# Performance work log

Measured on AMD Instinct MI355X. Metric: run time of the kernel, lower is better.

## Reference

```python
import math
import jax
import jax.numpy as jnp
from jax import lax
import numpy as np

D_MODEL = 2048
BATCH = 1
SEQ = 8192
DEPTH = 4

N_MEM = 256
Q_BLOCK = 128
RMS_EPS = 1e-6
NEG_INF = -1e30
MAX_POS_OFFSET = 1024

S5_WIDTH = 1024
S5_GROUP = 16
S5_GROUPS = S5_WIDTH // S5_GROUP
S5_STATE = 64
S5_DT_MIN = 1e-3
S5_DT_MAX = 1e-1

FOX_HEADS = 8
FOX_HEAD_DIM = 128
FOX_WIDTH = FOX_HEADS * FOX_HEAD_DIM
FOX_FORGET_BIAS = 2.0

MEM_HEADS = 4
MEM_HEAD_DIM = 128
MEM_WIDTH = MEM_HEADS * MEM_HEAD_DIM

MLA_HEADS = 8
MLA_Q_RANK = 512
MLA_KV_RANK = 512
MLA_NOPE = 128
MLA_ROPE = 64
MLA_V = 128
MLA_WIDTH = MLA_HEADS * MLA_V
ROPE_THETA = 10000.0

NSA_HEADS = 8
NSA_KV_GROUPS = 2
NSA_HEAD_DIM = 128
NSA_WIDTH = NSA_HEADS * NSA_HEAD_DIM
NSA_KV = NSA_KV_GROUPS * NSA_HEAD_DIM
NSA_CMP_LEN = 32
NSA_CMP_STRIDE = 16
NSA_CMP_HIDDEN = 256
NSA_SLC_BLOCK = 64
NSA_SLC_TOPK = 16
NSA_WINDOW = 512
FORCE_SCORE = 1e6

T5_BUCKETS = 32
T5_MAX_DIST = 1024

N_EVEN = (DEPTH + 1) // 2
N_ODD = DEPTH // 2
EVEN_SPLITS = (S5_WIDTH, S5_WIDTH, FOX_WIDTH, FOX_WIDTH, FOX_WIDTH, FOX_HEADS, FOX_WIDTH, MEM_WIDTH, MEM_WIDTH)
ODD_SPLITS = (MLA_Q_RANK, MLA_KV_RANK, MLA_ROPE, MLA_WIDTH, NSA_WIDTH, NSA_KV, NSA_KV, NSA_KV, NSA_KV, NSA_KV, NSA_KV, 3 * NSA_HEADS, NSA_WIDTH, MEM_WIDTH, MEM_WIDTH)
EVEN_IN = sum(EVEN_SPLITS)
ODD_IN = sum(ODD_SPLITS)
MIX_WIDTH = S5_WIDTH + FOX_WIDTH + MEM_WIDTH


def rms_norm(x, g):
    xf = x.astype(jnp.float32)
    y = xf * lax.rsqrt(jnp.mean(xf * xf, axis=-1, keepdims=True) + RMS_EPS)
    return (y * g.astype(jnp.float32)).astype(x.dtype)


def split_cols(h, sizes):
    return jnp.split(h, np.cumsum(sizes)[:-1].tolist(), axis=-1)


def rope(x, positions):
    half = x.shape[-1] // 2
    inv_freq = ROPE_THETA ** (-jnp.arange(half, dtype=jnp.float32) / half)
    ang = positions.astype(jnp.float32)[..., None] * inv_freq
    cos = jnp.cos(ang)[:, :, None, :]
    sin = jnp.sin(ang)[:, :, None, :]
    x1 = x[..., :half].astype(jnp.float32)
    x2 = x[..., half:].astype(jnp.float32)
    return jnp.concatenate([x1 * cos - x2 * sin, x1 * sin + x2 * cos], axis=-1).astype(x.dtype)


def t5_bucket(dist):
    n = jnp.maximum(dist, 0)
    max_exact = T5_BUCKETS // 2
    log_ratio = jnp.log(jnp.maximum(n, 1).astype(jnp.float32) / max_exact) / math.log(T5_MAX_DIST / max_exact)
    large = jnp.minimum(max_exact + (log_ratio * (T5_BUCKETS - max_exact)).astype(jnp.int32), T5_BUCKETS - 1)
    return jnp.where(n < max_exact, n, large)


def causal_block_attention(q, k, v, scale, log_decay=None):
    B_, L, H, _ = q.shape
    nblk = L // Q_BLOCK
    k_idx = jnp.arange(L)
    qb = q.reshape(B_, nblk, Q_BLOCK, H, -1).swapaxes(0, 1)
    cb = None if log_decay is None else log_decay.reshape(B_, nblk, Q_BLOCK, H).swapaxes(0, 1)
    ck = None if log_decay is None else log_decay.transpose(0, 2, 1)[:, :, None, :]

    def one_block(args):
        qi, ci, blk = args
        s = jnp.einsum('bqhd,bkhd->bhqk', qi, k, preferred_element_type=jnp.float32) * scale
        if ci is not None:
            s = s + ci.transpose(0, 2, 1)[..., None] - ck
        t = blk * Q_BLOCK + jnp.arange(Q_BLOCK)
        s = jnp.where(k_idx[None, :] <= t[:, None], s, NEG_INF)
        p = jax.nn.softmax(s, axis=-1)
        return jnp.einsum('bhqk,bkhd->bqhd', p.astype(v.dtype), v)

    o = lax.map(one_block, (qb, cb, jnp.arange(nblk)))
    return o.swapaxes(0, 1).reshape(B_, L, H, v.shape[-1])


def memory_attention(q, mem_kv):
    B_, L, _ = q.shape
    M = mem_kv.shape[1]
    qh = q.reshape(B_, L, MEM_HEADS, MEM_HEAD_DIM)
    km, vm = jnp.split(mem_kv, 2, axis=-1)
    km = km.reshape(B_, M, MEM_HEADS, MEM_HEAD_DIM)
    vm = vm.reshape(B_, M, MEM_HEADS, MEM_HEAD_DIM)
    s = jnp.einsum('blhd,bmhd->bhlm', qh, km, preferred_element_type=jnp.float32) * MEM_HEAD_DIM ** -0.5
    p = jax.nn.softmax(s, axis=-1)
    return jnp.einsum('bhlm,bmhd->blhd', p.astype(vm.dtype), vm).reshape(B_, L, MEM_WIDTH)


def s5_mixer(u, lam_re, lam_im, log_dt, b_re, b_im, c_re, c_im, d_skip, w_glu):
    f32 = jnp.float32
    B_, L, _ = u.shape
    uf = u.astype(f32).reshape(B_, L, S5_GROUPS, S5_GROUP)
    dt = jnp.exp(log_dt.astype(f32))[:, None]
    lr = lam_re.astype(f32)
    li = lam_im.astype(f32)
    mag = jnp.exp(lr * dt)
    ab_re = mag * jnp.cos(li * dt)
    ab_im = mag * jnp.sin(li * dt)
    den = lr * lr + li * li
    nr = ab_re - 1.0
    f_re = (nr * lr + ab_im * li) / den
    f_im = (ab_im * lr - nr * li) / den
    br = b_re.astype(f32)
    bim = b_im.astype(f32)
    bb_re = f_re[..., None] * br - f_im[..., None] * bim
    bb_im = f_re[..., None] * bim + f_im[..., None] * br
    bu_re = jnp.einsum('gpc,blgc->blgp', bb_re, uf)
    bu_im = jnp.einsum('gpc,blgc->blgp', bb_im, uf)
    a_re = jnp.broadcast_to(ab_re, bu_re.shape)
    a_im = jnp.broadcast_to(ab_im, bu_im.shape)

    def combine(e1, e2):
        a1r, a1i, b1r, b1i = e1
        a2r, a2i, b2r, b2i = e2
        return (a2r * a1r - a2i * a1i, a2r * a1i + a2i * a1r,
                a2r * b1r - a2i * b1i + b2r, a2r * b1i + a2i * b1r + b2i)

    _, _, xr, xi = lax.associative_scan(combine, (a_re, a_im, bu_re, bu_im), axis=1)
    y = (jnp.einsum('gcp,blgp->blgc', c_re.astype(f32), xr)
         - jnp.einsum('gcp,blgp->blgc', c_im.astype(f32), xi)
         + d_skip.astype(f32) * uf).reshape(B_, L, S5_WIDTH)
    z = jax.nn.gelu(y)
    z = z * jax.nn.sigmoid(z @ w_glu.astype(f32))
    return z.astype(u.dtype)


def mla_attention(c_q, c_kv, k_rope, positions, g_cq, g_ckv, w_uq, w_ukv):
    B_, L, _ = c_q.shape
    q = (rms_norm(c_q, g_cq) @ w_uq).reshape(B_, L, MLA_HEADS, MLA_NOPE + MLA_ROPE)
    q = jnp.concatenate([q[..., :MLA_NOPE], rope(q[..., MLA_NOPE:], positions)], axis=-1)
    kv = (rms_norm(c_kv, g_ckv) @ w_ukv).reshape(B_, L, MLA_HEADS, MLA_NOPE + MLA_V)
    kr = rope(k_rope[:, :, None, :], positions)
    k = jnp.concatenate([kv[..., :MLA_NOPE], jnp.broadcast_to(kr, (B_, L, MLA_HEADS, MLA_ROPE))], axis=-1)
    v = kv[..., MLA_NOPE:]
    o = causal_block_attention(q, k, v, (MLA_NOPE + MLA_ROPE) ** -0.5)
    return o.reshape(B_, L, MLA_WIDTH)


def nsa_attention(q, k_cmp, v_cmp, k_slc, v_slc, k_win, v_win, gate_logits, positions, t5_table, cmp_pe, cmp_w1, cmp_w2):
    f32 = jnp.float32
    B_, L, _ = q.shape
    G = NSA_KV_GROUPS
    R = NSA_HEADS // NSA_KV_GROUPS
    dh = NSA_HEAD_DIM
    scale = dh ** -0.5
    nblk = L // Q_BLOCK
    qh = q.reshape(B_, L, G, R, dh)
    k_cmp, v_cmp, k_slc, v_slc, k_win, v_win = [t.reshape(B_, L, G, dh) for t in (k_cmp, v_cmp, k_slc, v_slc, k_win, v_win)]
    gates = jax.nn.sigmoid(gate_logits.astype(f32)).reshape(B_, L, G, R, 3)

    n_cmp = (L - NSA_CMP_LEN) // NSA_CMP_STRIDE + 1
    cmp_idx = np.arange(n_cmp)[:, None] * NSA_CMP_STRIDE + np.arange(NSA_CMP_LEN)[None, :]

    def compress(t, pe, w1, w2):
        blocks = t[:, cmp_idx] + pe[None, None, :, None, :]
        blocks = blocks.transpose(0, 1, 3, 2, 4).reshape(B_, n_cmp, G, NSA_CMP_LEN * dh)
        return jax.nn.gelu(blocks @ w1) @ w2

    kc = compress(k_cmp, cmp_pe[0], cmp_w1[0], cmp_w2[0])
    vc = compress(v_cmp, cmp_pe[1], cmp_w1[1], cmp_w2[1])
    cmp_end = cmp_idx[:, -1]
    cmp_end_j = jnp.asarray(cmp_end)
    pos_cmp = positions[:, cmp_end]

    n_slc = L // NSA_SLC_BLOCK
    n_top = min(NSA_SLC_TOPK, n_slc)
    cs = np.arange(n_cmp) * NSA_CMP_STRIDE
    ss = np.arange(n_slc) * NSA_SLC_BLOCK
    ov = np.clip(np.minimum(cs[:, None] + NSA_CMP_LEN, ss[None, :] + NSA_SLC_BLOCK) - np.maximum(cs[:, None], ss[None, :]), 0, None) / NSA_CMP_LEN
    overlap = jnp.asarray(ov, jnp.float32)
    k_slc_g = k_slc.transpose(0, 2, 1, 3)
    v_slc_g = v_slc.transpose(0, 2, 1, 3)

    k_win_p = jnp.pad(k_win, ((0, 0), (NSA_WINDOW, 0), (0, 0), (0, 0)))
    v_win_p = jnp.pad(v_win, ((0, 0), (NSA_WINDOW, 0), (0, 0), (0, 0)))
# ... rest of the reference not shown
```

## Files before the change

### kernel.hip

```cpp
#include <hip/hip_runtime.h>
#include <hip/hip_cooperative_groups.h>
#include <cstdio>
#include <cstdint>
namespace cg = cooperative_groups;

typedef unsigned short bf16;
typedef short bf16x8 __attribute__((ext_vector_type(8)));
typedef float f32x16 __attribute__((ext_vector_type(16)));
typedef float f32x4 __attribute__((ext_vector_type(4)));
typedef __bf16 bf2v __attribute__((ext_vector_type(2)));
typedef float f2v __attribute__((ext_vector_type(2)));

#define DI __device__ __forceinline__
#define MFMA32(a, b, c) __builtin_amdgcn_mfma_f32_32x32x16_bf16((a), (b), (c), 0, 0, 0)

#ifndef LB2
#define LB2 2
#endif
#ifndef REP_PH
#define REP_PH -1
#endif
#ifndef PHM
#define PHM 1023
#endif
// ... 3 lines not shown

constexpr int L = 8192;
constexpr int DM = 2048;
constexpr int NPE = 7296;
constexpr int NPO = 6784;
constexpr int EVEN_IN = 7176;
constexpr int ODD_IN = 6744;
constexpr int MIXW = 2560;
constexpr float LOG2E = 1.4426950408889634f;
constexpr float NEG = -1e30f;
constexpr float EPS = 1e-6f;

constexpr size_t MB = 1024 * 1024;
constexpr size_t WS_WIN = 0;
constexpr size_t WS_WOUT = WS_WIN + 30 * MB;
constexpr size_t WS_WMEM = WS_WOUT + 10 * MB;
constexpr size_t WS_WMISC = WS_WMEM + 4 * MB;
constexpr size_t WS_XN = WS_WMISC + 8 * MB;
constexpr size_t WS_MEMN = WS_XN + 32 * MB;
constexpr size_t WS_P = WS_MEMN + 1 * MB;
constexpr size_t WS_MIXED = WS_P + 114 * MB;
constexpr size_t WS_MEMK = WS_MIXED + 40 * MB;
constexpr size_t WS_MEMVT = WS_MEMK + 256 * 1024;
constexpr size_t WS_ROPEC = WS_MEMVT + 256 * 1024;
constexpr size_t WS_ROPES = WS_ROPEC + 1 * MB;
constexpr size_t WS_FLOG = WS_ROPES + 1 * MB;
constexpr size_t WS_CUML = WS_FLOG + 1 * MB;
constexpr size_t WS_CT = WS_CUML + 256 * 1024;
constexpr size_t WS_S5P = WS_CT + 4096;
constexpr size_t WS_S5E = WS_S5P + 1 * MB;
constexpr size_t WS_CMPB = WS_S5E + 2 * MB;
constexpr size_t WS_CTR = WS_CMPB + 64 * 1024;
constexpr size_t WS_BAR = WS_CTR + 4096;
constexpr size_t WS_VAR = WS_BAR + 16384;
constexpr size_t WS_Z = WS_VAR;
constexpr size_t WS_VTFOX = WS_Z + 16 * MB;
constexpr size_t WS_QMLA = WS_VAR;
constexpr size_t WS_KMLA = WS_QMLA + 24 * MB;
constexpr size_t WS_VTMLA = WS_KMLA + 16 * MB;
constexpr size_t WS_VTSLC = WS_VTMLA + 16 * MB;
constexpr size_t WS_VTWIN = WS_VTSLC + 4 * MB;
constexpr size_t WS_HID = WS_VTWIN + 4 * MB;
constexpr size_t WS_KC = WS_HID + 1 * MB;
constexpr size_t WS_VCT = WS_KC + 256 * 1024;
constexpr size_t WS_NSAO = WS_VCT + 256 * 1024;
constexpr size_t WS_END = WS_NSAO + 32 * MB;
constexpr size_t WM_GLU = 0;
constexpr size_t WM_UQ = 0;
constexpr size_t WM_UKV = WM_UQ + 1536 * 512 * 2;
constexpr size_t WM_W1 = WM_UKV + 2048 * 512 * 2;
constexpr size_t WM_W2 = WM_W1 + 2 * 256 * 4096 * 2;

constexpr int SM_EXTRA = 73728;
constexpr int SM_TOTAL = 73728 + 1024;

struct Params {
  const float *x, *mem;
  const int* pos;
  const float *norm_g, *mem_norm_g, *final_norm_g, *t5, *w_out, *mem_w_kv, *even_w_in, *lam_re, *lam_im, *log_dt,
      *b_re, *b_im, *c_re, *c_im, *s5_d, *w_glu, *fox_b_f, *odd_w_in, *g_cq, *g_ckv, *w_uq, *w_ukv, *cmp_pe,
      *cmp_w1, *cmp_w2;
  float* out;
  char* ws;
};

DI unsigned pack2(float a, float b) {
  f2v v = {a, b};
// ... 184 lines not shown
};

template <class AF, class Epi>
DI void gemm_tile(AF af, const bf16* __restrict__ Bt, int ldb, int K, char* smem, Epi epi) {
  const int tid = otid(), lane = tid & 63, w = tid >> 6, r = lane & 31, h = lane >> 5;
  const int wm = w >> 1, wn = w & 1;
  bf16* As = (bf16*)smem;
  bf16* Bs = As + 2 * 128 * 72;
  f32x16 acc[2][2];
#pragma unroll
  for (int a = 0; a < 2; ++a)
#pragma unroll
    for (int b = 0; b < 2; ++b)
#pragma unroll
      for (int i = 0; i < 16; ++i) acc[a][b][i] = 0.f;
  uint4 ra0_0, ra0_1, ra0_2, ra0_3, rb0_0, rb0_1, rb0_2, rb0_3, ra1_0, ra1_1, ra1_2, ra1_3, rb1_0, rb1_1, rb1_2, rb1_3;
#define LD1(S, I, K0)                                                                  \
  {                                                                                    \
    int c = tl + 256 * I;                                                              \
    int row = c >> 3, kc = (c & 7) * 8;                                                \
    ra##S##_##I = *(const uint4*)af(row, (K0) + kc);                                   \
    rb##S##_##I = *(const uint4*)(Bt + (size_t)row * ldb + (K0) + kc);                 \
  }
#define ST1(S, I, BUF)                                                                 \
  {                                                                                    \
    int c = tid + 256 * I;                                                             \
    int row = c >> 3, kc = (c & 7) * 8;                                                \
    *(uint4*)(As + (BUF) * 9216 + row * 72 + kc) = ra##S##_##I;                        \
    *(uint4*)(Bs + (BUF) * 9216 + row * 72 + kc) = rb##S##_##I;                        \
  }
#define GLOAD(S, K0) { const int tl = otid(); LD1(S, 0, K0) LD1(S, 1, K0) LD1(S, 2, K0) LD1(S, 3, K0) }
#define SSTORE(S, BUF) { ST1(S, 0, BUF) ST1(S, 1, BUF) ST1(S, 2, BUF) ST1(S, 3, BUF) }
  auto compute = [&](int buf) {
    const bf16* a_ = As + buf * 9216;
    const bf16* b_ = Bs + buf * 9216;
#pragma unroll
    for (int ks = 0; ks < 4; ++ks) {
      bf16x8 fa[2], fb[2];
#pragma unroll
      for (int mb = 0; mb < 2; ++mb) fa[mb] = *(const bf16x8*)(a_ + (wm * 64 + mb * 32 + r) * 72 + ks * 16 + h * 8);
#pragma unroll
      for (int nb = 0; nb < 2; ++nb) fb[nb] = *(const bf16x8*)(b_ + (wn * 64 + nb * 32 + r) * 72 + ks * 16 + h * 8);
#pragma unroll
      for (int mb = 0; mb < 2; ++mb)
#pragma unroll
        for (int nb = 0; nb < 2; ++nb) acc[mb][nb] = MFMA32(fa[mb], fb[nb], acc[mb][nb]);
    }
  };
  __syncthreads();
  const int nk = K >> 6;
  GLOAD(0, 0);
  SSTORE(0, 0);
  GLOAD(0, 64);
  __syncthreads();
  for (int kt = 0; kt < nk; kt += 2) {
    if (kt + 2 < nk) GLOAD(1, (kt + 2) * 64);
    compute(0);
    SSTORE(0, 1);
    __syncthreads();
    if (kt + 3 < nk) GLOAD(0, (kt + 3) * 64);
    compute(1);
    if (kt + 2 < nk) SSTORE(1, 0);
    __syncthreads();
  }
#undef GLOAD
#undef SSTORE
#undef LD1
#undef ST1
  float* Cs = (float*)smem;
#pragma unroll
  for (int mb = 0; mb < 2; ++mb)
#pragma unroll
    for (int nb = 0; nb < 2; ++nb)
#pragma unroll
      for (int i = 0; i < 16; ++i)
        Cs[(wm * 64 + mb * 32 + crow(i, h)) * 132 + wn * 64 + nb * 32 + r] = acc[mb][nb][i];
  __syncthreads();
  epi(Cs);
}

DI void tile_map(int t, int ntn, int& tm, int& tn) {
  const int per = 8 * ntn;
  const int grp = t / per, rem = t - grp * per;
  tm = grp * 8 + (rem & 7);
  tn = rem >> 3;
}
template <class F>
DI void epi_rows(const float* Cs, F f) {
  const int tid = otid();
#pragma unroll
  for (int j = 0; j < 8; ++j) {
    int c = tid + 256 * j;
    int row = c >> 4, cc = (c & 15) * 8;
    float v[8];
    float4 a = *(const float4*)(Cs + row * 132 + cc);
    float4 b = *(const float4*)(Cs + row * 132 + cc + 4);
    v[0] = a.x; v[1] = a.y; v[2] = a.z; v[3] = a.w; v[4] = b.x; v[5] = b.y; v[6] = b.z; v[7] = b.w;
    f(row, cc, v);
  }
}
template <class F>
DI void epi_cols(const float* Cs, F f) {
  const int tid = otid();
#pragma unroll
  for (int j = 0; j < 8; ++j) {
    int c = tid + 256 * j;
    int col = c & 127, r8 = (c >> 7) * 8;
    float v[8];
#pragma unroll
    for (int e = 0; e < 8; ++e) v[e] = Cs[(r8 + e) * 132 + col];
    f(col, r8, v);
  }
}
// ... 48 lines not shown
    for (int i = 0; i < 16; ++i) s[kb][i] = 0.f;
#pragma unroll
    for (int ks = 0; ks < DK / 16; ++ks) {
      bf16x8 a = *(const bf16x8*)(Ks + (kb * 32 + r) * (DK + 8) + ks * 16 + h * 8);
      s[kb] = MFMA32(a, qf[ks], s[kb]);
    }
  }
  float mx = m;
#pragma unroll
  for (int kb = 0; kb < 2; ++kb)
#pragma unroll
    for (int i = 0; i < 16; ++i) {
      int kl = kb * 32 + crow(i, h);
      float v = sf(s[kb][i], kl, auxs[kl]);
      s[kb][i] = v;
      mx = fmaxf(mx, v);
    }
  mx = fmaxf(mx, __shfl_xor(mx, 32));
  float alpha = ex2(m - mx);
  m = mx;
  float psum = 0.f;
#pragma unroll
  for (int kb = 0; kb < 2; ++kb)
#pragma unroll
    for (int i = 0; i < 16; ++i) {
      float pv = ex2(s[kb][i] - mx);
      s[kb][i] = pv;
      psum += pv;
    }
  l = l * alpha + psum;
  ph(0, s[0]);
  ph(1, s[1]);
  if (PV) {
#pragma unroll
    for (int d = 0; d < 4; ++d)
#pragma unroll
      for (int i = 0; i < 16; ++i) o[d][i] *= alpha;
#pragma unroll
    for (int st = 0; st < 4; ++st) {
      const int kb = st >> 1, s2 = st & 1;
      uint4 pu;
      pu.x = pack2(s[kb][8 * s2 + 0], s[kb][8 * s2 + 1]);
      pu.y = pack2(s[kb][8 * s2 + 2], s[kb][8 * s2 + 3]);
      pu.z = pack2(s[kb][8 * s2 + 4], s[kb][8 * s2 + 5]);
      pu.w = pack2(s[kb][8 * s2 + 6], s[kb][8 * s2 + 7]);
      bf16x8 pf = __builtin_bit_cast(bf16x8, pu);
#pragma unroll
      for (int d = 0; d < 4; ++d) {
        const bf16* vp = Vs + (d * 32 + r) * 68 + st * 16 + 4 * h;
        uint2 lo = *(const uint2*)vp;
        uint2 hi = *(const uint2*)(vp + 8);
        uint4 vu = make_uint4(lo.x, lo.y, hi.x, hi.y);
        bf16x8 vf = __builtin_bit_cast(bf16x8, vu);
        o[d] = MFMA32(vf, pf, o[d]);
      }
    }
  }
}

struct NoHook { DI void operator()(int, const f32x16&) const {} };

template <int DK, bool PV, bool PF, class Ctx>
DI void attn_run(const bf16x8 (&qf)[DK / 16], f32x16 (&o)[4], float& m, float& l, const bf16* K1, int ldk1,
                 const bf16* K2, int ldk2, const bf16* Vt, int ldv, int first, Ctx& ctx, char* smem) {
  const int tid = otid();
  int tcur = first;
  if (tcur < 0) return;
  constexpr int CPR = DK / 8;
  constexpr int NKC = DK / 32;
  uint4 rk0, rk1, rk2, rk3, rk4 = make_uint4(0, 0, 0, 0), rk5 = make_uint4(0, 0, 0, 0), rv[4];
// ... 18 lines not shown
    if (NKC > 4) { rk4 = ldk(4, key0); rk5 = ldk(5, key0); }
    const int tl = otid();
#pragma unroll
    for (int i = 0; i < 4; ++i) {
      int c = tl + 256 * i;
      int d = c >> 3, cc = c & 7;
      rv[i] = *(const uint4*)(Vt + (size_t)d * ldv + key0 + cc * 8);
    }
    raux = (tid < 64) ? ctx.aux(key0 + tid) : 0.f;
  };
  auto sstore = [&]() {
    stk(0, rk0); stk(1, rk1); stk(2, rk2); stk(3, rk3);
    if (NKC > 4) { stk(4, rk4); stk(5, rk5); }
#pragma unroll
    for (int i = 0; i < 4; ++i) {
      int c = tid + 256 * i;
      int d = c >> 3, cc = c & 7;
      uint2* dst = (uint2*)(Vs + d * 68 + cc * 8);
      dst[0] = make_uint2(rv[i].x, rv[i].y);
      dst[1] = make_uint2(rv[i].z, rv[i].w);
    }
    if (tid < 64) ((float*)(smem + AT_AUX))[tid] = raux;
  };
  if (PF) gload(tcur * 64);
  while (tcur >= 0) {
    __syncthreads();
    if (!PF) gload(tcur * 64);
    sstore();
    __syncthreads();
    int tnext = ctx.next(tcur);
    if (PF && tnext >= 0) gload(tnext * 64);
    if (!ctx.skip(tcur)) {
      const int tc = tcur;
      attn_tile<DK, PV>(qf, o, m, l, smem,
                        [&](float s, int kl, float ax) { return ctx.score(s, tc * 64 + kl, ax, tc); },
                        [&](int kb, const f32x16& pt) { ctx.hook(kb, pt, tc); });
    }
    tcur = tnext;
  }
}

template <int DK>
DI void load_q(bf16x8 (&qf)[DK / 16], const bf16* qrow, int h) {
#pragma unroll
  for (int ks = 0; ks < DK / 16; ++ks) qf[ks] = *(const bf16x8*)(qrow + ks * 16 + h * 8);
}
DI void zero_o(f32x16 (&o)[4]) {
#pragma unroll
  for (int d = 0; d < 4; ++d)
#pragma unroll
    for (int i = 0; i < 16; ++i) o[d][i] = 0.f;
}

struct CtxCausal {
  int tq, q0w, last; float sc;
  DI int next(int t) const { return t + 1 <= last ? t + 1 : -1; }
  DI float aux(int) const { return 0.f; }
  DI bool skip(int t) const { return t * 64 > q0w + 31; }
  DI float score(float s, int key, float, int) const { return key <= tq ? s * sc : NEG; }
  DI void hook(int, const f32x16&, int) const {}
};
struct CtxFox {
  int tq, q0w, last; float sc, cq; const float* cuml; const float* cpre;
  DI int next(int t) const { return t + 1 <= last ? t + 1 : -1; }
  DI float aux(int key) const { return cuml[key] + cpre[key >> 7]; }
  DI bool skip(int t) const { return t * 64 > q0w + 31; }
  DI float score(float s, int key, float ax, int) const { return key <= tq ? s * sc + (cq - ax) * LOG2E : NEG; }
  DI void hook(int, const f32x16&, int) const {}
};
struct CtxMem {
  float sc;
  DI int next(int t) const { return t + 1 < 4 ? t + 1 : -1; }
  DI float aux(int) const { return 0.f; }
  DI bool skip(int) const { return false; }
  DI float score(float s, int, float, int) const { return s * sc; }
  DI void hook(int, const f32x16&, int) const {}
};

DI void store_out_A(const f32x16 (&o)[4], float inv_l, const bf16* grow, bf16* orow, int h) {
#pragma unroll
  for (int d = 0; d < 4; ++d)
#pragma unroll
    for (int i4 = 0; i4 < 4; ++i4) {
      int dv0 = d * 32 + 8 * i4 + 4 * h;
      uint2 gu = *(const uint2*)(grow + dv0);
      float g0 = bflo(gu.x), g1 = bfhi(gu.x), g2 = bflo(gu.y), g3 = bfhi(gu.y);
      uint2 ou;
      ou.x = pack2(o[d][4 * i4 + 0] * inv_l * silu(g0), o[d][4 * i4 + 1] * inv_l * silu(g1));
      ou.y = pack2(o[d][4 * i4 + 2] * inv_l * silu(g2), o[d][4 * i4 + 3] * inv_l * silu(g3));
      *(uint2*)(orow + dv0) = ou;
    }
}

        struct CtxCmp {
          int tq, posq, last; float sc; const float* lutr; const int* pos; float invl; float* imp; int ql; bool p2;
          DI int next(int t) const { return t + 1 <= last ? t + 1 : -1; }
          DI float aux(int key) const { int n = key < 511 ? key : 510; return __int_as_float(pos[16 * n + 31]); }
          DI bool skip(int) const { return false; }
          DI float score(float s, int key, float ax, int) const {
            bool valid = (16 * key + 31 <= tq) && key < 511;
            int d = posq - __float_as_int(ax);
            d = d < 0 ? 0 : (d > 799 ? 799 : d);
            return valid ? s * sc + lutr[d] : NEG;
          }
          DI void hook(int kb, const f32x16& pt, int tc) const {
            if (!p2) return;
            const int lane = otid() & 63, h = lane >> 5, r = lane & 31;
#pragma unroll
            for (int gq = 0; gq < 4; ++gq) {
              float p3 = 0.5f * pt[4 * gq + 3];
              float vm = (pt[4 * gq] + pt[4 * gq + 1] + pt[4 * gq + 2] + p3) * invl;
              float vs = p3 * invl;
              vm += __shfl_xor(vm, 8); vm += __shfl_xor(vm, 16);
              vs += __shfl_xor(vs, 8); vs += __shfl_xor(vs, 16);
              int j = tc * 16 + kb * 8 + 2 * gq + h;
              if (r < 8) { atomicAdd(&imp[ql * 132 + j], vm); atomicAdd(&imp[ql * 132 + j + 1], vs); }
            }
          }
        };
struct CtxSlc {
  int tq, posq; float sc; const float* lutr; const int* pos; unsigned long long ulo, uhi, mlo, mhi;
  DI bool inu(int j) const {
    unsigned long long a = (ulo >> (j & 63)) & (j < 64 ? 1ull : 0ull);
    unsigned long long b = (uhi >> (j & 63)) & (j >= 64 ? 1ull : 0ull);
    return (a | b) != 0ull;
  }
  DI bool mine(int j) const {
    unsigned long long a = (mlo >> (j & 63)) & (j < 64 ? 1ull : 0ull);
    unsigned long long b = (mhi >> (j & 63)) & (j >= 64 ? 1ull : 0ull);
    return (a | b) != 0ull;
  }
  DI int next(int t) const { for (int j = t + 1; j < 128; ++j) if (inu(j)) return j; return -1; }
  DI float aux(int key) const { return __int_as_float(pos[key]); }
  DI bool skip(int) const { return false; }
  DI float score(float s, int key, float ax, int t) const {
    bool valid = mine(t) && key <= tq;
    int d = posq - __float_as_int(ax);
    d = d < 0 ? 0 : (d > 799 ? 799 : d);
    return valid ? s * sc + lutr[d] : NEG;
  }
  DI void hook(int, const f32x16&, int) const {}
};
struct CtxWin {
  int tq, posq, last; float sc; const float* lutr; const int* pos;
  DI int next(int t) const { return t + 1 <= last ? t + 1 : -1; }
  DI float aux(int key) const { return __int_as_float(pos[key]); }
  DI bool skip(int) const { return false; }
  DI float score(float s, int key, float ax, int) const {
    bool valid = key <= tq && (tq - key) < 512;
    int d = posq - __float_as_int(ax);
    d = d < 0 ? 0 : (d > 799 ? 799 : d);
    return valid ? s * sc + lutr[d] : NEG;
  }
  DI void hook(int, const f32x16&, int) const {}
};

#define XB_TMO      128
#define XB_XCNT(j)  (256  + 64 * (j))
#define XB_XSUB(j)  (1280 + 64 * (j))
#define XB_XGEN(j)  (2304 + 64 * (j))
#define XB_TOP      3328
#define XB_TOPGEN   3392
#define XCD_BAR_WORDS 3456
#define XB_SPIN_CAP (1u << 18)
#define LAS __attribute__((address_space(3)))

__device__ __forceinline__ unsigned xb_ld(unsigned* p)              { return __hip_atomic_load(p, __ATOMIC_RELAXED, __HIP_MEMORY_SCOPE_AGENT); }
__device__ __forceinline__ unsigned xb_add(unsigned* p, unsigned v) { return __hip_atomic_fetch_add(p, v, __ATOMIC_RELAXED, __HIP_MEMORY_SCOPE_AGENT); }
__device__ __forceinline__ unsigned xb_xcc_id() { return (unsigned)__builtin_amdgcn_s_getreg((3 << 11) | 20) & 0xFu; }
#define XB_SPIN(cond, bar) do { unsigned _sp = 0; while (cond) { __builtin_amdgcn_s_sleep(1); \
    if ((++_sp & 255u) == 0u) { if (xb_ld(&(bar)[XB_TMO])) break; if (_sp > XB_SPIN_CAP) { atomicAdd(&(bar)[XB_TMO], 1u); break; } } } } while (0)

struct XcdBarrier {
    unsigned* bar; unsigned x;
    volatile LAS unsigned* st;
};

__device__ __forceinline__ XcdBarrier xcd_barrier_post(unsigned* bar, volatile LAS unsigned* st) {
    XcdBarrier b; b.bar = bar; b.x = xb_xcc_id(); b.st = st;
    if (threadIdx.x == 0) (void)xb_add(&bar[XB_XCNT(b.x)], 1u);
    return b;
}
__device__ __forceinline__ void xcd_barrier_complete(unsigned* bar, unsigned x, unsigned& nloc, unsigned& nx) {
    const unsigned G = gridDim.x * gridDim.y * gridDim.z;
    unsigned sum, cnt, mine, sp = 0u;
    for (;;) {
// ... 49 lines not shown
  for (int ph = ph_lo; ph <= ph_hi; ++ph) {
    if (ph > ph_lo) {
      if (ph == ph_lo + 1) cg::this_grid().sync();
      else xcd_barrier(xbar);
    }
    const int nrep = (ph == REP_PH) ? 2 : 1;
    for (int rep = 0; rep < nrep; ++rep) {
    if (rep) cg::this_grid().sync();
    const int tid = otid(), lane = tid & 63, w = tid >> 6, r = lane & 31, h = lane >> 5;
    const int vb = (bid & 7) * (nb >> 3) + (bid >> 3);
    char* ws = p.ws + (tid - (int)threadIdx.x);
    bf16* XN = (bf16*)(ws + WS_XN);
    bf16* P = (bf16*)(ws + WS_P);
    bf16* MIXED = (bf16*)(ws + WS_MIXED);
    float* ROPEC = (float*)(ws + WS_ROPEC);
    float* ROPES = (float*)(ws + WS_ROPES);
    float* hbuf = p.out;
    int* CTR = (int*)(ws + WS_CTR);
    auto fetch_task = [&](int* ctr) {
      __syncthreads();
      if (tid == 0) s_task = atomicAdd(ctr, 1);
      __syncthreads();
      return s_task;
    };
    const int layer = ph == 0 ? 0 : (ph - 1) / 6;
    const int sub = ph == 0 ? -1 : (ph - 1) % 6;
    const bool even = (layer & 1) == 0;
    const int li = layer >> 1;
    const int NP = even ? NPE : NPO;

    if ((PHM & 1) && (ph == 0 || sub == 5)) {
      if (ph == 0) {
        if (bid == 0 && tid < 64) CTR[tid] = 0;
        for (int i = bid * 256 + tid; i < L * 32; i += nb * 256) {
          int t = i >> 5, f = i & 31;
          float inv = powf(10000.f, -(float)f / 32.f);
          float ang = (float)p.pos[t] * inv;
          ROPEC[i] = cosf(ang);
          ROPES[i] = sinf(ang);
        }
        for (int row = bid * 4 + w; row < 256; row += nb * 4)
          norm_row_bf16(p.mem + (size_t)row * DM, p.mem_norm_g, (bf16*)(ws + WS_MEMN) + (size_t)row * DM, lane);
      }
      const int nl = ph == 0 ? 0 : layer + 1;
      if (nl < 4) {
        const float* src = ph == 0 ? p.x : hbuf;
        for (int row = bid * 4 + w; row < L; row += nb * 4)
          norm_row_bf16(src + (size_t)row * DM, p.norm_g + nl * DM, XN + (size_t)row * DM, lane);
      } else {
        for (int row = bid * 4 + w; row < L; row += nb * 4) norm_row_f32(hbuf + (size_t)row * DM, p.final_norm_g, lane);
      }
    }
    if ((PHM & 2) && (ph == 0 || sub == 4)) {
      const int nl = ph == 0 ? 0 : layer + 1;
      if (nl < 4) {
        const bool ne = (nl & 1) == 0;
        const int nli = nl >> 1;
        const int s0 = ne ? SET_IN_EVEN : SET_IN_ODD, s2 = ne ? SET_MISC_EVEN : SET_MISC_ODD;
        const int c0 = cvt_set_count(p, s0, nli), c1 = cvt_set_count(p, SET_MEM, nl), c2 = cvt_set_count(p, s2, nli);
        const int cx = ne ? 16 : 32;
        for (int t = bid; t < c0 + c1 + c2 + cx; t += nb) {
          if (t < c0) cvt_set_task(p, s0, nli, t, smem);
          else if (t < c0 + c1) cvt_set_task(p, SET_MEM, nl, t - c0, smem);
          else if (t < c0 + c1 + c2) cvt_set_task(p, s2, nli, t - c0 - c1, smem);
          else {
            int e = t - c0 - c1 - c2;
// ... 7 lines not shown
              float abr = mag * cosf(lim * dt), abi = mag * sinf(lim * dt);
              float den = lr * lr + lim * lim;
              float nr = abr - 1.f;
              float fre = (nr * lr + abi * lim) / den;
              float fim = (abi * lr - nr * lim) / den;
              S5P[gp] = abr;
              S5P[4096 + gp] = abi;
              float ar = abr, ai = abi;
#pragma unroll
              for (int q = 0; q < 7; ++q) { float nr2 = ar * ar - ai * ai; ai = 2.f * ar * ai; ar = nr2; }
              S5P[8192 + gp] = ar;
              S5P[12288 + gp] = ai;
              const float* br = p.b_re + (size_t)nli * 65536 + gp * 16;
              const float* bi = p.b_im + (size_t)nli * 65536 + gp * 16;
#pragma unroll
              for (int c = 0; c < 16; ++c) {
                S5P[16384 + gp * 16 + c] = fre * br[c] - fim * bi[c];
                S5P[16384 + 65536 + gp * 16 + c] = fre * bi[c] + fim * br[c];
              }
            } else {
              int which = e >> 4, part = e & 15;
              const float* pe = p.cmp_pe + (size_t)(nli * 2 + which) * 4096 + part * 256;
              const float* w1 = p.cmp_w1 + ((size_t)(nli * 2 + which) * 4096 + part * 256) * 256 + tid;
              float acc = 0.f;
#pragma unroll 8
              for (int k = 0; k < 256; ++k) acc += pe[k] * w1[(size_t)k * 256];
              ((float*)(ws + WS_CMPB))[(which * 16 + part) * 256 + tid] = acc;
            }
          }
        }
      }
    }
    if ((PHM & 4) && sub == 0) {
      const int ntn = NP / 128;
      const int n_in = 64 * ntn;
      const bf16* Win = (const bf16*)(ws + WS_WIN);
      for (int t = vb; t < n_in + 16; t += nb) {
        if (t < n_in) {
          int tm, tn;
          tile_map(t, ntn, tm, tn);
          const int m0 = tm * 128, n0 = tn * 128;
          ALin af{XN + (size_t)m0 * DM, DM};
          if (even) {
            gemm_tile(af, Win + (size_t)n0 * DM, DM, DM, smem, [&](const float* Cs) {
              if (n0 >= 4096 && n0 < 5120) {
                bf16* VT = (bf16*)(ws + WS_VTFOX);
                epi_cols(Cs, [&](int col, int r8, const float* v) {
                  *(uint4*)(VT + (size_t)(n0 - 4096 + col) * L + m0 + r8) = pack8(v);
                });
              } else if (n0 == 7168) {
                float* FL = (float*)(ws + WS_FLOG);
                for (int i = tid; i < 128 * 8; i += 256) {
                  int row = i >> 3, c = i & 7;
                  FL[(size_t)(m0 + row) * 8 + c] = Cs[row * 132 + c];
                }
              } else {
                epi_rows(Cs, [&](int row, int cc, const float* v) {
                  *(uint4*)(P + (size_t)(m0 + row) * NPE + n0 + cc) = pack8(v);
                });
              }
            });
          } else {
            gemm_tile(af, Win + (size_t)n0 * DM, DM, DM, smem, [&](const float* Cs) {
              if (n0 == 3840 || n0 == 3968 || n0 == 4352 || n0 == 4480) {
                bf16* VT = (n0 < 4096) ? (bf16*)(ws + WS_VTSLC) + (size_t)(n0 - 3840) * L
                                       : (bf16*)(ws + WS_VTWIN) + (size_t)(n0 - 4352) * L;
                epi_cols(Cs, [&](int col, int r8, const float* v) {
                  *(uint4*)(VT + (size_t)col * L + m0 + r8) = pack8(v);
                });
              } else if (n0 == 6656) {
                epi_rope(Cs, 0, m0, ROPEC, ROPES, 1.f, [&](int row, int cl, const float* v) {
                  *(uint4*)(P + (size_t)(m0 + row) * NPO + 6656 + cl) = pack8(v);
                });
                float* GT = (float*)(ws + WS_FLOG);
                for (int i = tid; i < 128 * 24; i += 256) {
                  int row = i / 24, c = i % 24;
                  GT[(size_t)(m0 + row) * 24 + c] = Cs[row * 132 + 64 + c];
                }
              } else {
                epi_rows(Cs, [&](int row, int cc, const float* v) {
                  *(uint4*)(P + (size_t)(m0 + row) * NPO + n0 + cc) = pack8(v);
                });
              }
            });
          }
        } else {
          const int t2 = t - n_in;
          const int m0 = (t2 >> 3) * 128, n0 = (t2 & 7) * 128;
          ALin af{(const bf16*)(ws + WS_MEMN) + (size_t)m0 * DM, DM};
          gemm_tile(af, (const bf16*)(ws + WS_WMEM) + (size_t)n0 * DM, DM, DM, smem, [&](const float* Cs) {
            if (n0 < 512) {
              bf16* MK = (bf16*)(ws + WS_MEMK);
              epi_rows(Cs, [&](int row, int cc, const float* v) {
                *(uint4*)(MK + (size_t)(m0 + row) * 512 + n0 + cc) = pack8(v);
              });
            } else {
// ... 444 lines not shown
          const int nfree = 16 - nforced;
          const float a0 = ip[j0], a1 = ip[j1];
          int r0 = 0, r1 = 0;
          for (int jj = 0; jj <= cur; ++jj) {
            bool fj = (jj == 0) || (jj == cur) || (jj == cur - 1);
            if (fj) continue;
            float vj = ip[jj];
            r0 += (vj > a0 || (vj == a0 && jj < j0)) ? 1 : 0;
            r1 += (vj > a1 || (vj == a1 && jj < j1)) ? 1 : 0;
          }
          bool s0 = v0 && (f0 || r0 < nfree);
          bool s1 = v1 && (f1 || r1 < nfree);
          unsigned long long b0 = __ballot(s0), b1 = __ballot(s1);
          if (lane == 0) {
            sel[qq * 4 + 0] = (unsigned)b0; sel[qq * 4 + 1] = (unsigned)(b0 >> 32);
            sel[qq * 4 + 2] = (unsigned)b1; sel[qq * 4 + 3] = (unsigned)(b1 >> 32);
          }
        }
        __syncthreads();
        unsigned un0, un1, un2, un3;
        {
          un0 = sel[r * 4 + 0]; un1 = sel[r * 4 + 1]; un2 = sel[r * 4 + 2]; un3 = sel[r * 4 + 3];
#pragma unroll
          for (int of = 1; of < 32; of <<= 1) {
            un0 |= __shfl_xor(un0, of); un1 |= __shfl_xor(un1, of); un2 |= __shfl_xor(un2, of); un3 |= __shfl_xor(un3, of);
          }
          un0 = __builtin_amdgcn_readfirstlane(un0); un1 = __builtin_amdgcn_readfirstlane(un1);
          un2 = __builtin_amdgcn_readfirstlane(un2); un3 = __builtin_amdgcn_readfirstlane(un3);
        }
        {
          CtxSlc cs{tq, posq, sc, lutr, pos, (unsigned long long)un0 | ((unsigned long long)un1 << 32),
                    (unsigned long long)un2 | ((unsigned long long)un3 << 32),
                    (unsigned long long)sel[ql * 4] | ((unsigned long long)sel[ql * 4 + 1] << 32),
                    (unsigned long long)sel[ql * 4 + 2] | ((unsigned long long)sel[ql * 4 + 3] << 32)};
          zero_o(o);
          m = NEG; l = 0.f;
          attn_run<128, true, false>(qf, o, m, l, P + 3584 + g * 128, NPO, nullptr, 0,
                              (const bf16*)(ws + WS_VTSLC) + (size_t)g * 128 * L, L, 0, cs, smem);
          lt = l + __shfl_xor(l, 32);
          float gs = sigm(GT[(size_t)tq * 24 + head * 3 + 1]) / lt;
#pragma unroll
          for (int d = 0; d < 4; ++d)
#pragma unroll
            for (int i4 = 0; i4 < 4; ++i4) {
              int dv0 = d * 32 + 8 * i4 + 4 * h;
              float4 v = *(float4*)(orow + dv0);
              v.x += o[d][4 * i4] * gs; v.y += o[d][4 * i4 + 1] * gs; v.z += o[d][4 * i4 + 2] * gs; v.w += o[d][4 * i4 + 3] * gs;
              *(float4*)(orow + dv0) = v;
            }
        }
        {
          const int kfirst = q0 - 511 > 0 ? (q0 - 511) >> 6 : 0;
          CtxWin cwn{tq, posq, (q0 + 31) >> 6, sc, lutr, pos};
          zero_o(o);
          m = NEG; l = 0.f;
          attn_run<128, true, false>(qf, o, m, l, P + 4096 + g * 128, NPO, nullptr, 0,
                              (const bf16*)(ws + WS_VTWIN) + (size_t)g * 128 * L, L, kfirst, cwn, smem);
          lt = l + __shfl_xor(l, 32);
          float gs = sigm(GT[(size_t)tq * 24 + head * 3 + 2]) / lt;
          const bf16* grow = P + (size_t)tq * NPO + 4608 + head * 128;
          bf16* mrow = MIXED + (size_t)tq * MIXW + 1024 + head * 128;
#pragma unroll
          for (int d = 0; d < 4; ++d)
#pragma unroll
            for (int i4 = 0; i4 < 4; ++i4) {
              int dv0 = d * 32 + 8 * i4 + 4 * h;
              float4 v = *(float4*)(orow + dv0);
              v.x += o[d][4 * i4] * gs; v.y += o[d][4 * i4 + 1] * gs; v.z += o[d][4 * i4 + 2] * gs; v.w += o[d][4 * i4 + 3] * gs;
              uint2 gu = *(const uint2*)(grow + dv0);
              uint2 ou;
              ou.x = pack2(v.x * silu(bflo(gu.x)), v.y * silu(bfhi(gu.x)));
              ou.y = pack2(v.z * silu(bflo(gu.y)), v.w * silu(bfhi(gu.y)));
              *(uint2*)(mrow + dv0) = ou;
            }
        }
      }
    }
    if ((PHM & 512) && sub == 4) {
      const float* hin = layer == 0 ? p.x : hbuf;
      for (int t = vb; t < 64 * 16; t += nb) {
        int tm, tn;
        tile_map(t, 16, tm, tn);
        const int m0 = tm * 128, n0 = tn * 128;
        ALin af{MIXED + (size_t)m0 * MIXW, MIXW};
        gemm_tile(af, (const bf16*)(ws + WS_WOUT) + (size_t)n0 * MIXW, MIXW, MIXW, smem, [&](const float* Cs) {
          const int tid2 = otid();
#pragma unroll
          for (int j = 0; j < 16; ++j) {
            int c = tid2 + 256 * j;
            int row = c >> 5, cc = (c & 31) * 4;
            float4 a = *(const float4*)(Cs + row * 132 + cc);
            float4 hv = *(const float4*)(hin + (size_t)(m0 + row) * DM + n0 + cc);
            hv.x += a.x; hv.y += a.y; hv.z += a.z; hv.w += a.w;
            *(float4*)(hbuf + (size_t)(m0 + row) * DM + n0 + cc) = hv;
          }
        });
      }
    }
    }
  }
}

extern "C" void kernel_launch(void* const* d_in, const int* in_sizes, int n_in, void* d_out, int out_size, void* d_ws,
                              size_t ws_size, hipStream_t stream) {
  Params p{};
  p.x = (const float*)d_in[0]; p.mem = (const float*)d_in[1]; p.pos = (const int*)d_in[2];
  p.norm_g = (const float*)d_in[3]; p.mem_norm_g = (const float*)d_in[4]; p.final_norm_g = (const float*)d_in[5];
  p.t5 = (const float*)d_in[6]; p.w_out = (const float*)d_in[7]; p.mem_w_kv = (const float*)d_in[8];
  p.even_w_in = (const float*)d_in[9]; p.lam_re = (const float*)d_in[10]; p.lam_im = (const float*)d_in[11];
  p.log_dt = (const float*)d_in[12]; p.b_re = (const float*)d_in[13]; p.b_im = (const float*)d_in[14];
  p.c_re = (const float*)d_in[15]; p.c_im = (const float*)d_in[16]; p.s5_d = (const float*)d_in[17];
  p.w_glu = (const float*)d_in[18]; p.fox_b_f = (const float*)d_in[19]; p.odd_w_in = (const float*)d_in[20];
  p.g_cq = (const float*)d_in[21]; p.g_ckv = (const float*)d_in[22]; p.w_uq = (const float*)d_in[23];
  p.w_ukv = (const float*)d_in[24]; p.cmp_pe = (const float*)d_in[25]; p.cmp_w1 = (const float*)d_in[26];
  p.cmp_w2 = (const float*)d_in[27];
  p.out = (float*)d_out; p.ws = (char*)d_ws;
  if (ws_size < WS_END) fprintf(stderr, "workspace too small: %zu < %zu\n", ws_size, (size_t)WS_END);
  static int grid_blocks = 0;
// ... 24 lines not shown
```

Before: 6.119 ms.

## Widen GEMM tiles to 128x256, causal fast path, skip idle alpha rescale

The input projection and output projection now use a new 128x256 GEMM tile routine that writes its two 128-column halves out through the existing epilogue. This roughly doubles A-tile reuse, at the cost of more registers and a single-buffered shared-memory pipeline. The old GEMM compute loop is rewritten with explicit fragment loads and sched barriers. Causal and FoX attention tiles lying fully below the diagonal take a score path without the mask. The output rescale is skipped when the running max is unchanged, and selection attention skips tiles that no lane selected. A per-block position-max table is computed for a selection fast path, but that path is disabled (HAS_FAST false).

```diff
diff --git a/kernel.hip b/kernel.hip
--- a/kernel.hip
+++ b/kernel.hip
@@ -59,7 +59,8 @@
 constexpr size_t WS_CMPB = WS_S5E + 2 * MB;
 constexpr size_t WS_CTR = WS_CMPB + 64 * 1024;
 constexpr size_t WS_BAR = WS_CTR + 4096;
-constexpr size_t WS_VAR = WS_BAR + 16384;
+constexpr size_t WS_POSMAX = WS_BAR + 16384;
+constexpr size_t WS_VAR = WS_POSMAX + 4096;
 constexpr size_t WS_Z = WS_VAR;
 constexpr size_t WS_VTFOX = WS_Z + 16 * MB;
 constexpr size_t WS_QMLA = WS_VAR;
@@ -310,20 +311,27 @@
 #define GLOAD(S, K0) { const int tl = otid(); LD1(S, 0, K0) LD1(S, 1, K0) LD1(S, 2, K0) LD1(S, 3, K0) }
 #define SSTORE(S, BUF) { ST1(S, 0, BUF) ST1(S, 1, BUF) ST1(S, 2, BUF) ST1(S, 3, BUF) }
   auto compute = [&](int buf) {
-    const bf16* a_ = As + buf * 9216;
-    const bf16* b_ = Bs + buf * 9216;
-#pragma unroll
-    for (int ks = 0; ks < 4; ++ks) {
-      bf16x8 fa[2], fb[2];
-#pragma unroll
-      for (int mb = 0; mb < 2; ++mb) fa[mb] = *(const bf16x8*)(a_ + (wm * 64 + mb * 32 + r) * 72 + ks * 16 + h * 8);
-#pragma unroll
-      for (int nb = 0; nb < 2; ++nb) fb[nb] = *(const bf16x8*)(b_ + (wn * 64 + nb * 32 + r) * 72 + ks * 16 + h * 8);
-#pragma unroll
-      for (int mb = 0; mb < 2; ++mb)
-#pragma unroll
-        for (int nb = 0; nb < 2; ++nb) acc[mb][nb] = MFMA32(fa[mb], fb[nb], acc[mb][nb]);
-    }
+    const bf16* a_ = As + buf * 9216 + (wm * 64 + r) * 72 + h * 8;
+    const bf16* b_ = Bs + buf * 9216 + (wn * 64 + r) * 72 + h * 8;
+    bf16x8 fa0, fa1, fb0, fb1, ga0, ga1, gb0, gb1, ha0, ha1, hb0, hb1, ia0, ia1, ib0, ib1;
+    fa0 = *(const bf16x8*)(a_ + 0);            fa1 = *(const bf16x8*)(a_ + 32 * 72);
+    fb0 = *(const bf16x8*)(b_ + 0);            fb1 = *(const bf16x8*)(b_ + 32 * 72);
+    ga0 = *(const bf16x8*)(a_ + 16);           ga1 = *(const bf16x8*)(a_ + 32 * 72 + 16);
+    gb0 = *(const bf16x8*)(b_ + 16);           gb1 = *(const bf16x8*)(b_ + 32 * 72 + 16);
+    ha0 = *(const bf16x8*)(a_ + 32);           ha1 = *(const bf16x8*)(a_ + 32 * 72 + 32);
+    hb0 = *(const bf16x8*)(b_ + 32);           hb1 = *(const bf16x8*)(b_ + 32 * 72 + 32);
+    ia0 = *(const bf16x8*)(a_ + 48);           ia1 = *(const bf16x8*)(a_ + 32 * 72 + 48);
+    ib0 = *(const bf16x8*)(b_ + 48);           ib1 = *(const bf16x8*)(b_ + 32 * 72 + 48);
+    __builtin_amdgcn_sched_barrier(0);
+    acc[0][0] = MFMA32(fa0, fb0, acc[0][0]); acc[0][1] = MFMA32(fa0, fb1, acc[0][1]);
+    acc[1][0] = MFMA32(fa1, fb0, acc[1][0]); acc[1][1] = MFMA32(fa1, fb1, acc[1][1]);
+    acc[0][0] = MFMA32(ga0, gb0, acc[0][0]); acc[0][1] = MFMA32(ga0, gb1, acc[0][1]);
+    acc[1][0] = MFMA32(ga1, gb0, acc[1][0]); acc[1][1] = MFMA32(ga1, gb1, acc[1][1]);
+    acc[0][0] = MFMA32(ha0, hb0, acc[0][0]); acc[0][1] = MFMA32(ha0, hb1, acc[0][1]);
+    acc[1][0] = MFMA32(ha1, hb0, acc[1][0]); acc[1][1] = MFMA32(ha1, hb1, acc[1][1]);
+    acc[0][0] = MFMA32(ia0, ib0, acc[0][0]); acc[0][1] = MFMA32(ia0, ib1, acc[0][1]);
+    acc[1][0] = MFMA32(ia1, ib0, acc[1][0]); acc[1][1] = MFMA32(ia1, ib1, acc[1][1]);
+    __builtin_amdgcn_sched_barrier(0);
   };
   __syncthreads();
   const int nk = K >> 6;
@@ -357,6 +365,75 @@
   epi(Cs);
 }
 
+
+template <class AF, class Epi>
+DI void gemm_tile2(AF af, const bf16* __restrict__ Bt, int ldb, int K, char* smem, int& n0ref, int nhalf, Epi epi) {
+  const int tid = otid(), lane = tid & 63, w = tid >> 6, r = lane & 31, h = lane >> 5;
+  const int wm = w >> 1, wn = w & 1;
+  bf16* As = (bf16*)smem;
+  bf16* Bs = As + 128 * 72;
+  f32x16 acc[2][4];
+#pragma unroll
+  for (int a = 0; a < 2; ++a)
+#pragma unroll
+    for (int b = 0; b < 4; ++b)
+#pragma unroll
+      for (int i = 0; i < 16; ++i) acc[a][b][i] = 0.f;
+  uint4 pa_0, pa_1, pa_2, pa_3, pb_0, pb_1, pb_2, pb_3, pb_4, pb_5, pb_6, pb_7;
+#define LDA2(I, K0) { int c = tl + 256 * I; int row = c >> 3, kc = (c & 7) * 8; pa_##I = *(const uint4*)af(row, (K0) + kc); }
+#define LDB2(I, K0) { int c = tl + 256 * I; int row = c >> 3, kc = (c & 7) * 8; pb_##I = *(const uint4*)(Bt + (size_t)row * ldb + (K0) + kc); }
+#define STA2(I) { int c = tid + 256 * I; int row = c >> 3, kc = (c & 7) * 8; *(uint4*)(As + row * 72 + kc) = pa_##I; }
+#define STB2(I) { int c = tid + 256 * I; int row = c >> 3, kc = (c & 7) * 8; *(uint4*)(Bs + row * 72 + kc) = pb_##I; }
+#define GLOAD2(K0) { const int tl = otid(); LDA2(0, K0) LDA2(1, K0) LDA2(2, K0) LDA2(3, K0) LDB2(0, K0) LDB2(1, K0) LDB2(2, K0) LDB2(3, K0) LDB2(4, K0) LDB2(5, K0) LDB2(6, K0) LDB2(7, K0) }
+#define SSTORE2() { STA2(0) STA2(1) STA2(2) STA2(3) STB2(0) STB2(1) STB2(2) STB2(3) STB2(4) STB2(5) STB2(6) STB2(7) }
+  const int nk = K >> 6;
+  GLOAD2(0);
+  const bf16* a_ = As + (wm * 64 + r) * 72 + h * 8;
+  const bf16* b_ = Bs + (wn * 128 + r) * 72 + h * 8;
+  for (int kt = 0; kt < nk; ++kt) {
+    __syncthreads();
+    SSTORE2();
+    __syncthreads();
+    if (kt + 1 < nk) GLOAD2((kt + 1) * 64);
+#pragma unroll
+    for (int ks = 0; ks < 4; ++ks) {
+      bf16x8 fa[2], fb[4];
+#pragma unroll
+      for (int mb = 0; mb < 2; ++mb) fa[mb] = *(const bf16x8*)(a_ + mb * 32 * 72 + ks * 16);
+#pragma unroll
+      for (int nb = 0; nb < 4; ++nb) fb[nb] = *(const bf16x8*)(b_ + nb * 32 * 72 + ks * 16);
+#pragma unroll
+      for (int mb = 0; mb < 2; ++mb)
+#pragma unroll
+        for (int nb = 0; nb < 4; ++nb) acc[mb][nb] = MFMA32(fa[mb], fb[nb], acc[mb][nb]);
+    }
+  }
+#undef LDA2
+#undef LDB2
+#undef STA2
+#undef STB2
+#undef GLOAD2
+#undef SSTORE2
+  float* Cs = (float*)smem;
+#pragma unroll
+  for (int hf = 0; hf < 2; ++hf) {
+    if (hf < nhalf) {
+      __syncthreads();
+      if (wn == hf) {
+#pragma unroll
+        for (int mb = 0; mb < 2; ++mb)
+#pragma unroll
+          for (int nb = 0; nb < 4; ++nb)
+#pragma unroll
+            for (int i = 0; i < 16; ++i) Cs[(wm * 64 + mb * 32 + crow(i, h)) * 132 + nb * 32 + r] = acc[mb][nb][i];
+      }
+      __syncthreads();
+      epi(Cs);
+      n0ref += 128;
+    }
+  }
+}
+
 DI void tile_map(int t, int ntn, int& tm, int& tn) {
   const int per = 8 * ntn;
   const int grp = t / per, rem = t - grp * per;
@@ -471,10 +548,12 @@
   ph(0, s[0]);
   ph(1, s[1]);
   if (PV) {
-#pragma unroll
-    for (int d = 0; d < 4; ++d)
-#pragma unroll
-      for (int i = 0; i < 16; ++i) o[d][i] *= alpha;
+    if (__builtin_amdgcn_ballot_w64(alpha != 1.f) != 0ull) {
+#pragma unroll
+      for (int d = 0; d < 4; ++d)
+#pragma unroll
+        for (int i = 0; i < 16; ++i) o[d][i] *= alpha;
+    }
 #pragma unroll
     for (int st = 0; st < 4; ++st) {
       const int kb = st >> 1, s2 = st & 1;
@@ -559,9 +638,15 @@
     if (PF && tnext >= 0) gload(tnext * 64);
     if (!ctx.skip(tcur)) {
       const int tc = tcur;
-      attn_tile<DK, PV>(qf, o, m, l, smem,
-                        [&](float s, int kl, float ax) { return ctx.score(s, tc * 64 + kl, ax, tc); },
-                        [&](int kb, const f32x16& pt) { ctx.hook(kb, pt, tc); });
+      if (Ctx::HAS_FAST && ctx.fast(tc)) {
+        attn_tile<DK, PV>(qf, o, m, l, smem,
+                          [&](float s, int kl, float ax) { return ctx.score_fast(s, tc * 64 + kl, ax, tc); },
+                          [&](int kb, const f32x16& pt) { ctx.hook(kb, pt, tc); });
+      } else {
+        attn_tile<DK, PV>(qf, o, m, l, smem,
+                          [&](float s, int kl, float ax) { return ctx.score(s, tc * 64 + kl, ax, tc); },
+                          [&](int kb, const f32x16& pt) { ctx.hook(kb, pt, tc); });
+      }
     }
     tcur = tnext;
   }
@@ -585,6 +670,9 @@
   DI float aux(int) const { return 0.f; }
   DI bool skip(int t) const { return t * 64 > q0w + 31; }
   DI float score(float s, int key, float, int) const { return key <= tq ? s * sc : NEG; }
+  static constexpr bool HAS_FAST = true;
+  DI bool fast(int t) const { return t * 64 + 63 <= q0w; }
+  DI float score_fast(float s, int, float, int) const { return s * sc; }
   DI void hook(int, const f32x16&, int) const {}
 };
 struct CtxFox {
@@ -593,6 +681,9 @@
   DI float aux(int key) const { return cuml[key] + cpre[key >> 7]; }
   DI bool skip(int t) const { return t * 64 > q0w + 31; }
   DI float score(float s, int key, float ax, int) const { return key <= tq ? s * sc + (cq - ax) * LOG2E : NEG; }
+  static constexpr bool HAS_FAST = true;
+  DI bool fast(int t) const { return t * 64 + 63 <= q0w; }
+  DI float score_fast(float s, int, float ax, int) const { return s * sc + (cq - ax) * LOG2E; }
   DI void hook(int, const f32x16&, int) const {}
 };
 struct CtxMem {
@@ -601,6 +692,9 @@
   DI float aux(int) const { return 0.f; }
   DI bool skip(int) const { return false; }
   DI float score(float s, int, float, int) const { return s * sc; }
+  static constexpr bool HAS_FAST = false;
+  DI bool fast(int) const { return false; }
+  DI float score_fast(float s, int, float, int) const { return s * sc; }
   DI void hook(int, const f32x16&, int) const {}
 };
 
@@ -630,6 +724,9 @@
             d = d < 0 ? 0 : (d > 799 ? 799 : d);
             return valid ? s * sc + lutr[d] : NEG;
           }
+          static constexpr bool HAS_FAST = false;
+          DI bool fast(int) const { return false; }
+          DI float score_fast(float s, int key, float ax, int t) const { return score(s, key, ax, t); }
           DI void hook(int kb, const f32x16& pt, int tc) const {
             if (!p2) return;
             const int lane = otid() & 63, h = lane >> 5, r = lane & 31;
@@ -647,6 +744,12 @@
         };
 struct CtxSlc {
   int tq, posq; float sc; const float* lutr; const int* pos; unsigned long long ulo, uhi, mlo, mhi;
+  const int* posmax; float bfar; int q0;
+  static constexpr bool HAS_FAST = false;
+  DI bool fast(int t) const {
+    return (t * 64 + 63 < q0) && (__builtin_amdgcn_ballot_w64(posq - posmax[t] < 799) == 0ull);
+  }
+  DI float score_fast(float s, int, float, int t) const { return mine(t) ? s * sc + bfar : NEG; }
   DI bool inu(int j) const {
     unsigned long long a = (ulo >> (j & 63)) & (j < 64 ? 1ull : 0ull);
     unsigned long long b = (uhi >> (j & 63)) & (j >= 64 ? 1ull : 0ull);
@@ -659,7 +762,7 @@
   }
   DI int next(int t) const { for (int j = t + 1; j < 128; ++j) if (inu(j)) return j; return -1; }
   DI float aux(int key) const { return __int_as_float(pos[key]); }
-  DI bool skip(int) const { return false; }
+  DI bool skip(int t) const { return __builtin_amdgcn_ballot_w64(mine(t)) == 0ull; }
   DI float score(float s, int key, float ax, int t) const {
     bool valid = mine(t) && key <= tq;
     int d = posq - __float_as_int(ax);
@@ -679,6 +782,9 @@
     d = d < 0 ? 0 : (d > 799 ? 799 : d);
     return valid ? s * sc + lutr[d] : NEG;
   }
+  static constexpr bool HAS_FAST = false;
+  DI bool fast(int) const { return false; }
+  DI float score_fast(float s, int key, float ax, int t) const { return score(s, key, ax, t); }
   DI void hook(int, const f32x16&, int) const {}
 };
 
@@ -794,6 +900,11 @@
     if ((PHM & 1) && (ph == 0 || sub == 5)) {
       if (ph == 0) {
         if (bid == 0 && tid < 64) CTR[tid] = 0;
+        if (bid == 1 % nb && tid < 128) {
+          int mx = p.pos[tid * 64];
+          for (int q = 1; q < 64; ++q) mx = max(mx, p.pos[tid * 64 + q]);
+          ((int*)(ws + WS_POSMAX))[tid] = mx;
+        }
         for (int i = bid * 256 + tid; i < L * 32; i += nb * 256) {
           int t = i >> 5, f = i & 31;
           float inv = powf(10000.f, -(float)f / 32.f);
@@ -867,17 +978,19 @@
       }
     }
     if ((PHM & 4) && sub == 0) {
-      const int ntn = NP / 128;
+      const int ntn = (NP / 128 + 1) / 2;
       const int n_in = 64 * ntn;
       const bf16* Win = (const bf16*)(ws + WS_WIN);
       for (int t = vb; t < n_in + 16; t += nb) {
         if (t < n_in) {
           int tm, tn;
           tile_map(t, ntn, tm, tn);
-          const int m0 = tm * 128, n0 = tn * 128;
+          const int m0 = tm * 128;
+          int n0 = tn * 256;
+          const int nhalf = (n0 + 128 < NP) ? 2 : 1;
           ALin af{XN + (size_t)m0 * DM, DM};
           if (even) {
-            gemm_tile(af, Win + (size_t)n0 * DM, DM, DM, smem, [&](const float* Cs) {
+            gemm_tile2(af, Win + (size_t)n0 * DM, DM, DM, smem, n0, nhalf, [&](const float* Cs) {
               if (n0 >= 4096 && n0 < 5120) {
                 bf16* VT = (bf16*)(ws + WS_VTFOX);
                 epi_cols(Cs, [&](int col, int r8, const float* v) {
@@ -896,7 +1009,7 @@
               }
             });
           } else {
-            gemm_tile(af, Win + (size_t)n0 * DM, DM, DM, smem, [&](const float* Cs) {
+            gemm_tile2(af, Win + (size_t)n0 * DM, DM, DM, smem, n0, nhalf, [&](const float* Cs) {
               if (n0 == 3840 || n0 == 3968 || n0 == 4352 || n0 == 4480) {
                 bf16* VT = (n0 < 4096) ? (bf16*)(ws + WS_VTSLC) + (size_t)(n0 - 3840) * L
                                        : (bf16*)(ws + WS_VTWIN) + (size_t)(n0 - 4352) * L;
@@ -1407,7 +1520,8 @@
           CtxSlc cs{tq, posq, sc, lutr, pos, (unsigned long long)un0 | ((unsigned long long)un1 << 32),
                     (unsigned long long)un2 | ((unsigned long long)un3 << 32),
                     (unsigned long long)sel[ql * 4] | ((unsigned long long)sel[ql * 4 + 1] << 32),
-                    (unsigned long long)sel[ql * 4 + 2] | ((unsigned long long)sel[ql * 4 + 3] << 32)};
+                    (unsigned long long)sel[ql * 4 + 2] | ((unsigned long long)sel[ql * 4 + 3] << 32),
+                    (const int*)(ws + WS_POSMAX), lutr[799], q0};
           zero_o(o);
           m = NEG; l = 0.f;
           attn_run<128, true, false>(qf, o, m, l, P + 3584 + g * 128, NPO, nullptr, 0,
@@ -1453,12 +1567,13 @@
     }
     if ((PHM & 512) && sub == 4) {
       const float* hin = layer == 0 ? p.x : hbuf;
-      for (int t = vb; t < 64 * 16; t += nb) {
+      for (int t = vb; t < 64 * 8; t += nb) {
         int tm, tn;
-        tile_map(t, 16, tm, tn);
-        const int m0 = tm * 128, n0 = tn * 128;
+        tile_map(t, 8, tm, tn);
+        const int m0 = tm * 128;
+        int n0 = tn * 256;
         ALin af{MIXED + (size_t)m0 * MIXW, MIXW};
-        gemm_tile(af, (const bf16*)(ws + WS_WOUT) + (size_t)n0 * MIXW, MIXW, MIXW, smem, [&](const float* Cs) {
+        gemm_tile2(af, (const bf16*)(ws + WS_WOUT) + (size_t)n0 * MIXW, MIXW, MIXW, smem, n0, 2, [&](const float* Cs) {
           const int tid2 = otid();
 #pragma unroll
           for (int j = 0; j < 16; ++j) {
```

Result: faster. 5.674 ms (-7.3%).
